# Kernel tuning notes

Measured on AMD Instinct MI355X. Metric: run time of the kernel, lower is better.

## Reference

```python
"""Bidirectional hybrid encoder layer (Hymba-style parallel head groups).

One combined input projection feeds two token mixers that read the same
(post-normalised) residual stream:
  * differential attention (Diff-Transformer) with symmetric ALiBi, 8 heads,
    swept over 128-query blocks;
  * order-2 Hyena gated long convolution with bidirectional implicit filters
    (forward + backward, each of length L = SEQ) applied via FFT.
Both group outputs are normalised, concatenated and mapped by one output
projection, followed by a dense squared-ReLU MLP. DeepNorm post-LN residuals.

Inputs: x (BATCH, SEQ, D_MODEL) float32 plus per-layer parameters stacked on a
leading DEPTH axis. Output: (BATCH, SEQ, D_MODEL).
"""
import math
import jax, jax.numpy as jnp
from jax import lax
import numpy as np

D_MODEL = 2048
BATCH = 8
SEQ = 2048
DEPTH = 1

MIX_WIDTH = D_MODEL
ATTN_WIDTH = MIX_WIDTH // 2
HYENA_WIDTH = MIX_WIDTH - ATTN_WIDTH
N_HEADS = 8
HEAD_DIM = ATTN_WIDTH // N_HEADS // 2
V_HEAD_DIM = 2 * HEAD_DIM
Q_BLOCK = 128
SHORT_CONV = 3
FILTER_EMB = 33
FILTER_HIDDEN = 64
DECAY_FAST = 0.3
DECAY_SLOW = 1.5
DECAY_TARGET = 1e-2
DECAY_SHIFT = 0.0
D_FF = 4 * D_MODEL
ALPHA = (2.0 * DEPTH) ** 0.25
BETA = (8.0 * DEPTH) ** -0.25
EPS = 1e-5
IN_COLS = 3 * ATTN_WIDTH + 3 * HYENA_WIDTH


def layer_norm(x, g, b):
    xf = x.astype(jnp.float32)
    mu = jnp.mean(xf, axis=-1, keepdims=True)
    var = jnp.mean(jnp.square(xf - mu), axis=-1, keepdims=True)
    y = (xf - mu) * lax.rsqrt(var + EPS) * g.astype(jnp.float32) + b.astype(jnp.float32)
    return y.astype(x.dtype)


def rms_norm(x, g):
    xf = x.astype(jnp.float32)
    y = xf * lax.rsqrt(jnp.mean(jnp.square(xf), axis=-1, keepdims=True) + EPS)
    return y * g.astype(jnp.float32)


def alibi_slopes(n_heads):
    return jnp.asarray(np.array([2.0 ** (-8.0 * (h + 1) / n_heads) for h in range(n_heads)], dtype=np.float32))


def diff_attention(q, k, v, lam, slopes):
    B, S = q.shape[0], q.shape[1]
    nb = S // Q_BLOCK
    scale = HEAD_DIM ** -0.5
    qb = jnp.moveaxis(q.reshape(B, nb, Q_BLOCK, N_HEADS, 2, HEAD_DIM), 1, 0)
    starts = jnp.arange(nb, dtype=jnp.int32) * Q_BLOCK
    key_pos = jnp.arange(S, dtype=jnp.int32)

    def block(args):
        q_i, start = args
        s = jnp.einsum("bqhcd,bkhcd->bhcqk", q_i, k, preferred_element_type=jnp.float32) * scale
        q_pos = start + jnp.arange(Q_BLOCK, dtype=jnp.int32)
        dist = jnp.abs(q_pos[:, None] - key_pos[None, :]).astype(jnp.float32)
        s = s - slopes[None, :, None, None, None] * dist[None, None, None]
        p = jax.nn.softmax(s, axis=-1)
        a = p[:, :, 0] - lam * p[:, :, 1]
        return jnp.einsum("bhqk,bkhe->bqhe", a.astype(v.dtype), v, preferred_element_type=jnp.float32)

    o = lax.map(block, (qb, starts))
    return jnp.moveaxis(o, 0, 1).reshape(B, S, N_HEADS, V_HEAD_DIM)


def hyena_filters(L, w1, b1, freq, w2, b2, w3):
    f32 = jnp.float32
    t = jnp.linspace(0.0, 1.0, L, dtype=f32)[:, None]
    bands = (FILTER_EMB - 1) // 2
    w = 2.0 * math.pi * jnp.arange(L, dtype=f32)[:, None] / L
    f = jnp.linspace(1e-4, bands - 1, bands, dtype=f32)[None, :]
    z = jnp.concatenate([t, jnp.cos(f * w), -jnp.sin(f * w)], axis=-1)
    fr = freq.astype(f32)
    h = jnp.sin(fr * (z @ w1.astype(f32) + b1.astype(f32)))
    h = jnp.sin(fr * (h @ w2.astype(f32) + b2.astype(f32)))
    h = h @ w3.astype(f32)
    max_decay = math.log(DECAY_TARGET) / DECAY_FAST
    min_decay = math.log(DECAY_TARGET) / DECAY_SLOW
    deltas = jnp.linspace(min_decay, max_decay, HYENA_WIDTH, dtype=f32)
    decay = jnp.exp(-t * jnp.abs(deltas)[None, :])
    h = h * (jnp.tile(decay, (1, 2)) + DECAY_SHIFT)
    return h[:, :HYENA_WIDTH], h[:, HYENA_WIDTH:]


def hyena_mixer(u, conv_w, conv_b, w1, b1, freq, w2, b2, w3, d_skip):
    L = u.shape[1]
    pad = SHORT_CONV // 2
    up = jnp.pad(u, ((0, 0), (pad, pad), (0, 0)))
    z = conv_b
    for j in range(SHORT_CONV):
        z = z + up[:, j:j + L] * conv_w[j]
    x1, x2, v = jnp.split(z, 3, axis=-1)
    hf, hb = hyena_filters(L, w1, b1, freq, w2, b2, w3)
    kern = jnp.concatenate([hf, jnp.zeros((1, HYENA_WIDTH), jnp.float32), hb[1:][::-1]], axis=0)
    n = 2 * L
    vg = (v * x2).astype(jnp.float32)
    y = jnp.fft.irfft(jnp.fft.rfft(vg, n=n, axis=1) * jnp.fft.rfft(kern, n=n, axis=0)[None], n=n, axis=1)[:, :L]
    y = y + vg * d_skip.astype(jnp.float32)
    return y * x1.astype(jnp.float32)


def setup_inputs(seed: int = 0) -> dict:
    key = jax.random.key(seed)
    ks = jax.random.split(key, 26)
    nrm = lambda k, s: jax.random.normal(k, s, dtype=jnp.float32)
    col_scale = np.ones((IN_COLS,), dtype=np.float32)
    col_scale[2 * ATTN_WIDTH:3 * ATTN_WIDTH] = BETA
    col_scale[3 * ATTN_WIDTH + 2 * HYENA_WIDTH:] = BETA
    return {
        "x": nrm(ks[0], (BATCH, SEQ, D_MODEL)),
        "w_in": nrm(ks[1], (DEPTH, D_MODEL, IN_COLS)) * (D_MODEL ** -0.5) * jnp.asarray(col_scale),
        "lambda_q1": nrm(ks[2], (DEPTH, HEAD_DIM)) * 0.1,
        "lambda_k1": nrm(ks[3], (DEPTH, HEAD_DIM)) * 0.1,
        "lambda_q2": nrm(ks[4], (DEPTH, HEAD_DIM)) * 0.1,
        "lambda_k2": nrm(ks[5], (DEPTH, HEAD_DIM)) * 0.1,
        "subln_g": 1.0 + 0.02 * nrm(ks[6], (DEPTH, V_HEAD_DIM)),
        "conv_w": nrm(ks[7], (DEPTH, SHORT_CONV, 3 * HYENA_WIDTH)) * (SHORT_CONV ** -0.5),
        "conv_b": 0.02 * nrm(ks[8], (DEPTH, 3 * HYENA_WIDTH)),
        "filt_w1": nrm(ks[9], (DEPTH, FILTER_EMB, FILTER_HIDDEN)) * (FILTER_EMB ** -0.5),
        "filt_b1": 0.1 * nrm(ks[10], (DEPTH, FILTER_HIDDEN)),
        "filt_freq": 1.0 + 0.01 * nrm(ks[11], (DEPTH, FILTER_HIDDEN)),
        "filt_w2": nrm(ks[12], (DEPTH, FILTER_HIDDEN, FILTER_HIDDEN)) * (FILTER_HIDDEN ** -0.5),
        "filt_b2": 0.1 * nrm(ks[13], (DEPTH, FILTER_HIDDEN)),
        "filt_w3": nrm(ks[14], (DEPTH, FILTER_HIDDEN, 2 * HYENA_WIDTH)) * (FILTER_HIDDEN ** -0.5) * 0.1,
        "hyena_skip": nrm(ks[15], (DEPTH, HYENA_WIDTH)),
        "hyena_gain": 1.0 + 0.02 * nrm(ks[16], (DEPTH, HYENA_WIDTH)),
        "w_out": nrm(ks[17], (DEPTH, MIX_WIDTH, D_MODEL)) * (MIX_WIDTH ** -0.5) * BETA,
        "ln1_g": 1.0 + 0.02 * nrm(ks[18], (DEPTH, D_MODEL)),
        "ln1_b": 0.02 * nrm(ks[19], (DEPTH, D_MODEL)),
        "w_ff1": nrm(ks[20], (DEPTH, D_MODEL, D_FF)) * (D_MODEL ** -0.5) * BETA,
        "w_ff2": nrm(ks[21], (DEPTH, D_FF, D_MODEL)) * (D_FF ** -0.5) * BETA,
        "ln2_g": 1.0 + 0.02 * nrm(ks[22], (DEPTH, D_MODEL)),
        "ln2_b": 0.02 * nrm(ks[23], (DEPTH, D_MODEL)),
    }


def reference(x, w_in, lambda_q1, lambda_k1, lambda_q2, lambda_k2, subln_g, conv_w, conv_b,
              filt_w1, filt_b1, filt_freq, filt_w2, filt_b2, filt_w3, hyena_skip, hyena_gain,
              w_out, ln1_g, ln1_b, w_ff1, w_ff2, ln2_g, ln2_b):
    B, S, _ = x.shape
    A = ATTN_WIDTH
    slopes = alibi_slopes(N_HEADS)
    for l in range(DEPTH):
        lam_init = 0.8 - 0.6 * math.exp(-0.3 * l)
        proj = jnp.einsum("bsd,dn->bsn", x, w_in[l])
        q = proj[..., :A].reshape(B, S, N_HEADS, 2, HEAD_DIM)
        k = proj[..., A:2 * A].reshape(B, S, N_HEADS, 2, HEAD_DIM)
        v = proj[..., 2 * A:3 * A].reshape(B, S, N_HEADS, V_HEAD_DIM)
        lam = (jnp.exp(jnp.sum(lambda_q1[l].astype(jnp.float32) * lambda_k1[l].astype(jnp.float32)))
               - jnp.exp(jnp.sum(lambda_q2[l].astype(jnp.float32) * lambda_k2[l].astype(jnp.float32)))
               + lam_init)
        att = diff_attention(q, k, v, lam, slopes)
        att = (rms_norm(att, subln_g[l]) * (1.0 - lam_init)).reshape(B, S, A).astype(x.dtype)
        hy = hyena_mixer(proj[..., 3 * A:], conv_w[l], conv_b[l], filt_w1[l], filt_b1[l], filt_freq[l],
                         filt_w2[l], filt_b2[l], filt_w3[l], hyena_skip[l])
        hy = rms_norm(hy, hyena_gain[l]).astype(x.dtype)
        mix = jnp.einsum("bsm,md->bsd", jnp.concatenate([att, hy], axis=-1), w_out[l])
        x = layer_norm(ALPHA * x + mix, ln1_g[l], ln1_b[l])
        h = jnp.square(jax.nn.relu(jnp.einsum("bsd,df->bsf", x, w_ff1[l])))
        x = layer_norm(ALPHA * x + jnp.einsum("bsf,fd->bsd", h, w_ff2[l]), ln2_g[l], ln2_b[l])
    return x
```

## Files before the change

### kernel.hip

```cpp
#include <hip/hip_runtime.h>
#include <hip/hip_cooperative_groups.h>
#include <cstdio>
#include <cstdint>
namespace cg = cooperative_groups;
namespace pg8 {
#define PG8_LAS __attribute__((address_space(3)))
typedef unsigned short bf16_t;
typedef short bf16x8 __attribute__((ext_vector_type(8)));
typedef float f32x4 __attribute__((ext_vector_type(4)));
typedef unsigned u32x4 __attribute__((ext_vector_type(4)));
constexpr int BM = 256, BK = 64, HALF = 128, HTB = HALF * BK * 2  , STAGE_BYTES = 8 * HTB, NXCD = 8, WGM = 8;

__host__ __device__ __forceinline__ int lds_byte(int r, int c) { const int st = (r >> 4) * 2 + (c >> 5), rr = r & 15, cc = c & 31, ob = rr * 64 + cc * 2; return st * 1024 + (ob ^ (((ob >> 9) & 1) << 5)); }
__host__ __device__ __forceinline__ void stage_rc(int b, int& R, int& C) { const int st = b / 1024, sb = b % 1024, swz = sb ^ (((sb >> 9) & 1) << 5); R = (st >> 1) * 16 + swz / 64; C = (st & 1) * 32 + (swz % 64) / 2; }
__host__ __device__ __forceinline__ int perm32(int rho) { const int n = rho >> 4, i = rho & 15; return 8 * (i >> 2) + 4 * n + (i & 3); }

struct Unit { int pm, pn; };
struct Gemm { const bf16_t* A; const bf16_t* Bt; int M, N, K; };

struct StaticOrder {
    int nM, nN, nwg, G, c;
    __host__ __device__ void init(int M, int N, int G_, int c_) { nM = M / BM; nN = N / BM; nwg = nM * nN; G = G_; c = c_; }
    __host__ __device__ bool next(int i, Unit& u) const {
        const long L = (long)i * G + c; if (L >= nwg) return false;
// ... 134 lines not shown
        }
        if constexpr (ALIGN_EPI) { if (wr == 0) PG8_BAR; }
        if constexpr (!Epi::AFTER_DRAIN) { E(acc, cur, wr, wc, fr, fq); S.done(cur); }
        if (!has_next) break;
#pragma unroll
        for (int a = 0; a < 2; ++a)
#pragma unroll
            for (int b = 0; b < 2; ++b)
#pragma unroll
                for (int m = 0; m < 4; ++m)
#pragma unroll
                    for (int n = 0; n < 2; ++n) acc[a][b][m][n] = (f32x4){0.f, 0.f, 0.f, 0.f};
        cur = nxt; cA = nA; cB = nB; ++ui;
        if constexpr (ALIGN_EPI) { if (wr == 1) PG8_BAR; }
    }
    PG8_WAIT_V(0);
    if constexpr (!ALIGN_EPI) { if (wr == 0) PG8_BAR; }
    PG8_BAR;
    if constexpr (Epi::AFTER_DRAIN) { E.fused(acc, cur, wr, wc, fr, fq, lds, wid, lane); S.done(cur); }
#undef PG8_SA
#undef PG8_SB
#undef PG8_STAGE
#undef PG8_LDA
#undef PG8_LDB
#undef PG8_MMA
#undef PG8_WAIT_V
#undef PG8_WAIT_L
#undef PG8_BAR
#undef PG8_SCHED
}
}
#define LAS __attribute__((address_space(3)))
typedef pg8::bf16_t bf16;
typedef unsigned u32x4 __attribute__((ext_vector_type(4)));
typedef unsigned u32x2 __attribute__((ext_vector_type(2)));
typedef float f32x4 __attribute__((ext_vector_type(4)));
typedef float f32x16 __attribute__((ext_vector_type(16)));
typedef short bf16x8 __attribute__((ext_vector_type(8)));
typedef short s16x4 __attribute__((ext_vector_type(4)));
constexpr int NWAVES = 8, NTHR = 512;
constexpr int DM = 2048, BATCH = 8, SEQ = 2048, M = BATCH * SEQ, INC = 6144, DFF = 8192, NCH = 1024;
constexpr float ALPHA = 1.189207115002721f;
constexpr float LN_EPS = 1e-5f, LOG2E = 1.4426950408889634f, QSCALE = 0.125f * LOG2E;
constexpr size_t MiB = 1u << 20;
constexpr size_t WS_WIN = 1 * MiB, WS_WOUT = 25 * MiB, WS_WFF1 = 33 * MiB, WS_WFF2 = 65 * MiB;
constexpr size_t WS_XB = 97 * MiB;
constexpr size_t WS_PROJ = 161 * MiB;
constexpr size_t WS_X1B = 353 * MiB;
constexpr size_t WS_YT = 353 * MiB, WS_VGT = 417 * MiB, WS_X1T = 449 * MiB, WS_FILT = 481 * MiB;
constexpr size_t WS_H = 97 * MiB;
constexpr size_t WS_END = 489 * MiB;
constexpr int LDS_BYTES = 131072;

__device__ __forceinline__ unsigned pk2(float lo, float hi) { return pg8::cvt_pk_bf16(lo, hi); }
__device__ __forceinline__ unsigned short f2bf(float f) { unsigned u = __builtin_bit_cast(unsigned, f); return (unsigned short)((u + 0x7fffu + ((u >> 16) & 1u)) >> 16); }
__device__ __forceinline__ float bflo(unsigned w) { return __uint_as_float(w << 16); }
__device__ __forceinline__ float bfhi(unsigned w) { return __uint_as_float(w & 0xffff0000u); }
__device__ __forceinline__ float wave_sum(float v) {
#pragma unroll
    for (int o = 1; o < 64; o <<= 1) v += __shfl_xor(v, o);
    return v;
}
__device__ __forceinline__ float half_swap_max(float v) { auto rr = __builtin_amdgcn_permlane32_swap(__float_as_uint(v), __float_as_uint(v), false, false); return fmaxf(__uint_as_float(rr[0]), __uint_as_float(rr[1])); }
__device__ __forceinline__ float half_swap_sum(float v) { auto rr = __builtin_amdgcn_permlane32_swap(__float_as_uint(v), __float_as_uint(v), false, false); return __uint_as_float(rr[0]) + __uint_as_float(rr[1]); }

struct Frame {
    LAS unsigned char* lds;
    int tid, lane, wave, vcu, G;
    const float *x, *w_in, *lq1, *lk1, *lq2, *lk2, *subg, *conv_w, *conv_b, *fw1, *fb1, *ffreq, *fw2, *fb2, *fw3, *hskip, *hgain, *w_out, *ln1g, *ln1b, *w_ff1, *w_ff2, *ln2g, *ln2b;
    float* out;
    bf16 *WinT, *WoutT, *Wff1T, *Wff2T, *xb, *mix, *proj, *x1b, *yT, *vgT, *x1T, *filt, *hbuf;
};

__device__ __forceinline__ void p0_transpose_item(const float* W, int K, int N, bf16* WT, LAS float* scr, int item, int lane) {
    const int nblk = N / 32, kb = item / nblk, nb = item % nblk, k0 = 64 * kb, n0 = 32 * nb;
#pragma unroll 8
    for (int i = 0; i < 32; ++i) { const int kk = 2 * i + (lane >> 5); scr[kk * 33 + (lane & 31)] = W[(size_t)(k0 + kk) * N + n0 + (lane & 31)]; }
    asm volatile("s_waitcnt lgkmcnt(0)" ::: "memory");
    const int c = lane & 7;
#pragma unroll
    for (int j = 0; j < 4; ++j) { const int n = (lane >> 3) + 8 * j; const LAS float* s = scr + (8 * c) * 33 + n;
        u32x4 o; o.x = pk2(s[0 * 33], s[1 * 33]); o.y = pk2(s[2 * 33], s[3 * 33]); o.z = pk2(s[4 * 33], s[5 * 33]); o.w = pk2(s[6 * 33], s[7 * 33]);
        *(u32x4*)(WT + (size_t)(n0 + n) * K + k0 + 8 * c) = o; }
    asm volatile("s_waitcnt lgkmcnt(0)" ::: "memory");
}
__device__ __forceinline__ void filter_item(Frame& F, int it) {
    LAS float* zs = (LAS float*)F.lds; LAS float* h1s = zs + 16 * 33; LAS float* h2s = h1s + 16 * 64;
    const int tid = F.tid, l0 = it * 16;
    for (int idx = tid; idx < 16 * 33; idx += NTHR) { const int r = idx / 33, e = idx - r * 33, l = l0 + r; float val;
        if (e == 0) val = (float)l / 2047.0f;
        else { const int j = (e - 1) & 15; const float f = 1e-4f + (float)j * ((15.0f - 1e-4f) / 15.0f); const float w = (6.283185307179586f * (float)l) / 2048.0f; const float a = f * w; val = (e <= 16) ? __cosf(a) : -__sinf(a); }
        zs[idx] = val; }
    __syncthreads();
    for (int idx = tid; idx < 1024; idx += NTHR) { const int r = idx >> 6, o = idx & 63; float a = F.fb1[o];
        for (int e = 0; e < 33; ++e) a += zs[r * 33 + e] * F.fw1[e * 64 + o];
        h1s[idx] = __sinf(F.ffreq[o] * a); }
    __syncthreads();
    for (int idx = tid; idx < 1024; idx += NTHR) { const int r = idx >> 6, o = idx & 63; float a = F.fb2[o];
        for (int e = 0; e < 64; ++e) a += h1s[r * 64 + e] * F.fw2[e * 64 + o];
        h2s[idx] = __sinf(F.ffreq[o] * a); }
    __syncthreads();
    const int n0 = tid * 4;
    f32x4 acc[16];
#pragma unroll
    for (int r = 0; r < 16; ++r) acc[r] = (f32x4){0.f, 0.f, 0.f, 0.f};
    for (int k = 0; k < 64; k += 4) {
        const f32x4 w0 = *(const f32x4*)(F.fw3 + (size_t)(k + 0) * 2048 + n0), w1 = *(const f32x4*)(F.fw3 + (size_t)(k + 1) * 2048 + n0),
                    w2 = *(const f32x4*)(F.fw3 + (size_t)(k + 2) * 2048 + n0), w3 = *(const f32x4*)(F.fw3 + (size_t)(k + 3) * 2048 + n0);
#pragma unroll
        for (int r = 0; r < 16; ++r) { const f32x4 hv = *(const LAS f32x4*)(h2s + r * 64 + k); acc[r] += w0 * hv.x + w1 * hv.y + w2 * hv.z + w3 * hv.w; }
    }
    const int ch0 = n0 & 1023; const bool fwd = n0 < 1024;
    const float DMIN = -3.0701134573253945f, DMAX = -15.350567286626972f;
#pragma unroll
    for (int e = 0; e < 4; ++e) { const int ch = ch0 + e; const float ad = fabsf(DMIN + (float)ch * ((DMAX - DMIN) / 1023.0f)); bf16* dst = F.filt + (size_t)ch * 4096;
#pragma unroll
        for (int r = 0; r < 16; ++r) { const int l = l0 + r; const float tl = (float)l / 2047.0f; const float val = acc[r][e] * __expf(-tl * ad);
            if (fwd) dst[2048 - l] = f2bf(val); else if (l >= 1) dst[2048 + l] = f2bf(val); }
        if (it == 0 && fwd) dst[0] = 0; }
    __syncthreads();
}
__device__ __forceinline__ void h1_item(Frame& F, int item) {
    const int cblk = item & 15, sblk = (item >> 4) & 31, b = item >> 9;
    const int tid = F.tid, s_l = tid >> 3, cg8 = tid & 7;
    const int s = sblk * 64 + s_l, c = cblk * 64 + cg8 * 8;
    const bf16* row = F.proj + ((size_t)(b * SEQ + s)) * INC + 3072 + c;
    float z[3][8];
#pragma unroll
    for (int a = 0; a < 3; ++a) { const bf16* p = row + a * 1024;
        u32x4 um = (u32x4){0u, 0u, 0u, 0u}, up = (u32x4){0u, 0u, 0u, 0u}; const u32x4 u0 = *(const u32x4*)p;
        if (s > 0) um = *(const u32x4*)(p - INC);
        if (s < SEQ - 1) up = *(const u32x4*)(p + INC);
        const float* cw = F.conv_w + a * 1024 + c; const float* cb = F.conv_b + a * 1024 + c;
#pragma unroll
        for (int e2 = 0; e2 < 4; ++e2) {
            const float m0 = bflo(um[e2]), m1 = bfhi(um[e2]), c0 = bflo(u0[e2]), c1 = bfhi(u0[e2]), p0 = bflo(up[e2]), p1 = bfhi(up[e2]);
            z[a][2 * e2]     = cb[2 * e2]     + m0 * cw[2 * e2]     + c0 * cw[3072 + 2 * e2]     + p0 * cw[6144 + 2 * e2];
            z[a][2 * e2 + 1] = cb[2 * e2 + 1] + m1 * cw[2 * e2 + 1] + c1 * cw[3072 + 2 * e2 + 1] + p1 * cw[6144 + 2 * e2 + 1]; } }
    LAS unsigned short* tv = (LAS unsigned short*)F.lds; LAS unsigned short* tx = tv + 64 * 66;
#pragma unroll
    for (int e = 0; e < 8; ++e) { tv[(cg8 * 8 + e) * 66 + s_l] = f2bf(z[2][e] * z[1][e]); tx[(cg8 * 8 + e) * 66 + s_l] = f2bf(z[0][e]); }
    __syncthreads();
    { const int c_l = tid >> 3, chunk = tid & 7;
      const LAS unsigned* pv = (const LAS unsigned*)(F.lds + c_l * 132 + chunk * 16); const LAS unsigned* px = (const LAS unsigned*)(F.lds + 64 * 132 + c_l * 132 + chunk * 16);
      u32x4 ov, ox; ov.x = pv[0]; ov.y = pv[1]; ov.z = pv[2]; ov.w = pv[3]; ox.x = px[0]; ox.y = px[1]; ox.z = px[2]; ox.w = px[3];
      const size_t go = ((size_t)((cblk * 64 + c_l) * 8 + b)) * 2048 + sblk * 64 + chunk * 8;
      *(u32x4*)(F.vgT + go) = ov; *(u32x4*)(F.x1T + go) = ox; }
    __syncthreads();
}
namespace att {
constexpr int KOFF = 0, VOFF = 32768, QOFF = 65536;
__device__ __forceinline__ int toff(int row, int ch) { return 256 * row + 16 * (ch ^ (((row & 3) << 2) | ((row >> 2) & 3))); }
#define MFMA32(a, b, c) __builtin_amdgcn_mfma_f32_32x32x16_bf16((a), (b), (c), 0, 0, 0)
__device__ __forceinline__ s16x4 vtr(const LAS unsigned char* p) { return __builtin_bit_cast(s16x4, __builtin_amdgcn_ds_read_tr16_b64_v4i16((LAS s16x4*)p)); }

__device__ __forceinline__ void attn_unit(LAS unsigned char* lds, const bf16* proj, bf16* mix, int b, int h, int qb, float lam, const float* subg) {
    const int tid = threadIdx.x, lane = tid & 63, r32 = lane & 31, hi = lane >> 5;
    const int wid = __builtin_amdgcn_readfirstlane(tid >> 6);
    const int c = wid & 1, qi = wid >> 1;
    const size_t rowbase = (size_t)b * SEQ;
    const int qpos = qb * 128 + qi * 32 + r32;
    bf16x8 qf[4];
    { const bf16* qg = proj + (rowbase + qpos) * INC + h * 128 + c * 64 + hi * 8;
#pragma unroll
      for (int d0 = 0; d0 < 4; ++d0) qf[d0] = *(const bf16x8*)(qg + d0 * 16); }
    const bf16* kvg = proj + rowbase * INC + 1024 + h * 128;
    size_t goff[2];
#pragma unroll
    for (int j = 0; j < 2; ++j) { const int row = 8 * wid + 4 * j + (lane >> 4); const int sw = ((lane >> 4) << 2) | ((2 * wid + j) & 3); goff[j] = (size_t)row * INC + 8 * ((lane & 15) ^ sw); }
#define ATT_STAGE(t_, buf_) do { const bf16* kt_ = kvg + (size_t)(t_) * 64 * INC; _Pragma("unroll") for (int j_ = 0; j_ < 2; ++j_) { \
        __builtin_amdgcn_global_load_lds((const unsigned*)(kt_ + goff[j_]), (LAS unsigned*)(lds + KOFF + (buf_) * 16384 + 256 * (8 * wid + 4 * j_)), 16, 0, 0); \
        __builtin_amdgcn_global_load_lds((const unsigned*)(kt_ + goff[j_] + 1024), (LAS unsigned*)(lds + VOFF + (buf_) * 16384 + 256 * (8 * wid + 4 * j_)), 16, 0, 0); } } while (0)
    ATT_STAGE(0, 0);
    asm volatile("s_waitcnt vmcnt(0)" ::: "memory");
    __syncthreads();
    const float sl2 = exp2f(-(float)(h + 1)) * LOG2E;
    const int swr = ((r32 & 3) << 2) | ((r32 >> 2) & 3);
    const LAS unsigned char* kbase = lds + KOFF + 256 * r32;
    const int i16 = lane & 15, g1 = (lane >> 4) & 1;
    int vaddr[4][2];
#pragma unroll
    for (int db = 0; db < 4; ++db)
#pragma unroll
        for (int sec = 0; sec < 2; ++sec) { const int swv = ((i16 >> 2) << 2) | (hi + 2 * sec); const int ch = 4 * db + 2 * g1 + ((i16 & 3) >> 1);
            vaddr[db][sec] = VOFF + 256 * (4 * hi + (i16 >> 2) + 8 * sec) + 16 * (ch ^ swv) + 8 * (i16 & 1); }
    f32x16 o[4];
#pragma unroll
    for (int db = 0; db < 4; ++db)
#pragma unroll
        for (int i = 0; i < 16; ++i) o[db][i] = 0.f;
    float mref = 0.f, lsum = 0.f;
    for (int t = 0; t < SEQ / 64; ++t) {
        const int buf = t & 1; const bool more = (t + 1 < SEQ / 64);
        if (more) ATT_STAGE(t + 1, buf ^ 1);
        f32x16 p[2];
#pragma unroll
        for (int kh = 0; kh < 2; ++kh) {
            const float basef = (float)(qpos - 64 * t - 32 * kh - 4 * hi);
            f32x16 acc;
#pragma unroll
            for (int i = 0; i < 16; ++i) { const float ti = basef - (float)((i & 3) + 8 * (i >> 2)); acc[i] = fmaf(-sl2, fabsf(ti), -mref); }
#pragma unroll
            for (int d0 = 0; d0 < 4; ++d0) { const int ch = c * 8 + d0 * 2 + hi;
                const bf16x8 kf = *(const LAS bf16x8*)(kbase + buf * 16384 + kh * 8192 + 16 * (ch ^ swr));
                acc = MFMA32(kf, qf[d0], acc); }
            p[kh] = acc;
        }
        float rm = fmaxf(p[0][0], p[1][0]);
#pragma unroll
        for (int i = 1; i < 16; ++i) rm = fmaxf(rm, fmaxf(p[0][i], p[1][i]));
        rm = half_swap_max(rm);
        if (t == 0 || __any(rm > 8.0f)) {
            const float delta = (t == 0) ? rm : fmaxf(rm, 0.f);
            mref += delta;
#pragma unroll
            for (int i = 0; i < 16; ++i) { p[0][i] -= delta; p[1][i] -= delta; }
            if (t != 0) { const float f = __builtin_amdgcn_exp2f(-delta); lsum *= f;
#pragma unroll
                for (int db = 0; db < 4; ++db) o[db] = o[db] * f; }
        }
        float sum = 0.f;
#pragma unroll
        for (int i = 0; i < 16; ++i) { p[0][i] = __builtin_amdgcn_exp2f(p[0][i]); p[1][i] = __builtin_amdgcn_exp2f(p[1][i]); sum += p[0][i] + p[1][i]; }
        lsum += sum;
        bf16x8 pfr[4];
#pragma unroll
        for (int kh = 0; kh < 2; ++kh)
#pragma unroll
            for (int sp = 0; sp < 2; ++sp) { u32x4 w; w.x = pk2(p[kh][8 * sp + 0], p[kh][8 * sp + 1]); w.y = pk2(p[kh][8 * sp + 2], p[kh][8 * sp + 3]); w.z = pk2(p[kh][8 * sp + 4], p[kh][8 * sp + 5]); w.w = pk2(p[kh][8 * sp + 6], p[kh][8 * sp + 7]);
                pfr[2 * kh + sp] = __builtin_bit_cast(bf16x8, w); }
#pragma unroll
        for (int db = 0; db < 4; ++db)
#pragma unroll
            for (int s = 0; s < 4; ++s) { const LAS unsigned char* vb = lds + buf * 16384 + 4096 * s;
                const s16x4 lo = vtr(vb + vaddr[db][0]), hi4 = vtr(vb + vaddr[db][1]);
                const bf16x8 vf = (bf16x8){lo[0], lo[1], lo[2], lo[3], hi4[0], hi4[1], hi4[2], hi4[3]};
                o[db] = MFMA32(vf, pfr[s], o[db]); }
        asm volatile("s_waitcnt vmcnt(0)" ::: "memory");
        __syncthreads();
    }
    const float lt = half_swap_sum(lsum);
    LAS float* xch = (LAS float*)(lds + QOFF + qi * 16384) + lane;
    if (c == 1) { const float inv = lam / lt;
#pragma unroll
        for (int db = 0; db < 4; ++db)
#pragma unroll
            for (int i = 0; i < 16; ++i) xch[(db * 16 + i) * 64] = o[db][i] * inv; }
    __syncthreads();
    if (c == 0) {
        const float inv = 1.0f / lt; float ss = 0.f;
#pragma unroll
        for (int db = 0; db < 4; ++db)
#pragma unroll
            for (int i = 0; i < 16; ++i) { const float v = o[db][i] * inv - xch[(db * 16 + i) * 64]; o[db][i] = v; ss += v * v; }
        ss = half_swap_sum(ss);
        const float rstd = (1.0f / sqrtf(ss * (1.0f / 128.0f) + LN_EPS)) * 0.8f;
        bf16* orow = mix + (rowbase + qpos) * DM + h * 128;
#pragma unroll
        for (int db = 0; db < 4; ++db)
#pragma unroll
            for (int g = 0; g < 4; ++g) { const int d = 32 * db + 8 * g + 4 * hi; const f32x4 gg = *(const f32x4*)(subg + d);
                u32x2 w; w.x = pk2(o[db][4 * g] * rstd * gg.x, o[db][4 * g + 1] * rstd * gg.y); w.y = pk2(o[db][4 * g + 2] * rstd * gg.z, o[db][4 * g + 3] * rstd * gg.w);
                *(u32x2*)(orow + d) = w; }
    }
    __syncthreads();
}
#undef ATT_STAGE
}

namespace hy {
constexpr int CPS = 8224, VGO = 8 * CPS, VGS = 4112, RSTG = VGO + 8 * VGS;
#define MFMA16(a, b, c) __builtin_amdgcn_mfma_f32_16x16x32_bf16((a), (b), (c), 0, 0, 0)
__device__ __forceinline__ void conv_unit(LAS unsigned char* lds, int c, const bf16* filt, const bf16* vgT, const bf16* x1T, bf16* yT, const float* dskip) {
    const int tid = threadIdx.x, lane = tid & 63; const int wid = __builtin_amdgcn_readfirstlane(tid >> 6);
    *(LAS u32x4*)(lds + RSTG + tid * 16) = *(const u32x4*)(filt + (size_t)c * 4096 + tid * 8);
#pragma unroll
    for (int k = 0; k < 4; ++k) { const int id = tid + 512 * k, bb = id >> 8, ch = id & 255; *(LAS u32x4*)(lds + VGO + bb * VGS + ch * 16) = *(const u32x4*)(vgT + ((size_t)(c * 8 + bb)) * 2048 + ch * 8); }
    __syncthreads();
    { const LAS unsigned short* R = (const LAS unsigned short*)(lds + RSTG);
      for (int id = tid; id < 8 * 513; id += NTHR) { const int sh = id / 513, m = id - sh * 513; const int n0 = 8 * m - sh; unsigned w[4];
#pragma unroll
          for (int jj = 0; jj < 4; ++jj) { const int na = n0 + 2 * jj, nb = na + 1; const unsigned lo = (na >= 0 && na < 4096) ? (unsigned)R[na] : 0u; const unsigned hi = (nb >= 0 && nb < 4096) ? (unsigned)R[nb] : 0u; w[jj] = lo | (hi << 16); }
          *(LAS u32x4*)(lds + sh * CPS + m * 16) = (u32x4){w[0], w[1], w[2], w[3]}; } }
    __syncthreads();
    const int i = lane & 15, kq = lane >> 4;
    f32x4 acc[16];
#pragma unroll
    for (int a = 0; a < 16; ++a) acc[a] = (f32x4){0.f, 0.f, 0.f, 0.f};
    const LAS unsigned char* abase = lds + (i & 7) * CPS + 16 * (256 - 32 * wid - (i >> 3) + kq - 30);
    const LAS unsigned char* bbase = lds + VGO + (i & 7) * VGS + 16 * kq;
    for (int sc = 0; sc < 4; ++sc) {
        bf16x8 bfr[16];
#pragma unroll
        for (int ci = 0; ci < 16; ++ci) bfr[ci] = *(const LAS bf16x8*)(bbase + 64 * (16 * sc + ci));
        const LAS unsigned char* ab = abase + 1024 * sc;
#pragma unroll
        for (int vv = 0; vv < 46; ++vv) {
            const bf16x8 af = *(const LAS bf16x8*)(ab + 32 * vv);
#pragma unroll
            for (int ci = 0; ci < 16; ++ci) { const int ai = 2 * ci - (vv - 15); if (ai >= 0 && ai < 16) acc[ai] = MFMA16(af, bfr[ci], acc[ai]); }
        }
    }
    if (i < 8) {
        const float dsk = dskip[c];
#pragma unroll
        for (int ai = 0; ai < 16; ++ai) { const int t = 16 * (16 * wid + ai) + 4 * kq;
            const u32x2 vg = *(const LAS u32x2*)(lds + VGO + i * VGS + 2 * t); const u32x2 x1 = *(const u32x2*)(x1T + ((size_t)(c * 8 + i)) * 2048 + t);
            const float y0 = (acc[ai][0] + bflo(vg.x) * dsk) * bflo(x1.x), y1 = (acc[ai][1] + bfhi(vg.x) * dsk) * bfhi(x1.x), y2 = (acc[ai][2] + bflo(vg.y) * dsk) * bflo(x1.y), y3 = (acc[ai][3] + bfhi(vg.y) * dsk) * bfhi(x1.y);
            u32x2 w; w.x = pk2(y0, y1); w.y = pk2(y2, y3); *(u32x2*)(yT + ((size_t)(c * 8 + i)) * 2048 + t) = w; }
    }
    __syncthreads();
}
}

__device__ __forceinline__ void h3_item(Frame& F, int item) {
    constexpr int RS = 2064;
    const int b = item >> 6, t0 = (item & 63) * 32, tid = F.tid;
#pragma unroll
    for (int k = 0; k < 8; ++k) { const int id = tid + 512 * k, c = id >> 2, chunk = id & 3;
        const u32x4 v = *(const u32x4*)(F.yT + ((size_t)(c * 8 + b)) * 2048 + t0 + chunk * 8);
        LAS unsigned char* base = F.lds + (chunk * 8) * RS + c * 2;
        *(LAS unsigned short*)(base + 0 * RS) = (unsigned short)(v.x & 0xffffu); *(LAS unsigned short*)(base + 1 * RS) = (unsigned short)(v.x >> 16);
        *(LAS unsigned short*)(base + 2 * RS) = (unsigned short)(v.y & 0xffffu); *(LAS unsigned short*)(base + 3 * RS) = (unsigned short)(v.y >> 16);
        *(LAS unsigned short*)(base + 4 * RS) = (unsigned short)(v.z & 0xffffu); *(LAS unsigned short*)(base + 5 * RS) = (unsigned short)(v.z >> 16);
        *(LAS unsigned short*)(base + 6 * RS) = (unsigned short)(v.w & 0xffffu); *(LAS unsigned short*)(base + 7 * RS) = (unsigned short)(v.w >> 16); }
    __syncthreads();
    const int t_l = tid >> 4, cgp = tid & 15;
    u32x4 d[8]; float ss = 0.f;
#pragma unroll
    for (int k = 0; k < 8; ++k) { d[k] = *(const LAS u32x4*)(F.lds + t_l * RS + (16 * k + cgp) * 16);
#pragma unroll
        for (int e = 0; e < 4; ++e) { const float a = bflo(d[k][e]), bq = bfhi(d[k][e]); ss += a * a + bq * bq; } }
    ss += __shfl_xor(ss, 1); ss += __shfl_xor(ss, 2); ss += __shfl_xor(ss, 4); ss += __shfl_xor(ss, 8);
    const float rstd = 1.0f / sqrtf(ss * (1.0f / 1024.0f) + LN_EPS);
    bf16* orow = F.mix + ((size_t)(b * SEQ + t0 + t_l)) * DM + 1024;
#pragma unroll
    for (int k = 0; k < 8; ++k) { const int c0 = (16 * k + cgp) * 8; const f32x4 g0 = *(const f32x4*)(F.hgain + c0), g1 = *(const f32x4*)(F.hgain + c0 + 4);
        u32x4 w; w.x = pk2(bflo(d[k].x) * rstd * g0.x, bfhi(d[k].x) * rstd * g0.y); w.y = pk2(bflo(d[k].y) * rstd * g0.z, bfhi(d[k].y) * rstd * g0.w);
        w.z = pk2(bflo(d[k].z) * rstd * g1.x, bfhi(d[k].z) * rstd * g1.y); w.w = pk2(bflo(d[k].w) * rstd * g1.z, bfhi(d[k].w) * rstd * g1.w);
        *(u32x4*)(orow + c0) = w; }
    __syncthreads();
}
__device__ __forceinline__ void ln_rows(Frame& F, float* buf, const float* g, const float* bt, bf16* ob) {
    const int gw = blockIdx.x * NWAVES + F.wave, NGW = F.G * NWAVES;
    for (int m = gw; m < M; m += NGW) {
        f32x4* row = (f32x4*)(buf + (size_t)m * DM) + F.lane;
        f32x4 v[8]; float s = 0.f;
#pragma unroll
        for (int j = 0; j < 8; ++j) { v[j] = row[64 * j]; s += (v[j].x + v[j].y) + (v[j].z + v[j].w); }
        const float mean = wave_sum(s) * (1.0f / DM); float s2 = 0.f;
#pragma unroll
        for (int j = 0; j < 8; ++j) { v[j] = v[j] - mean; s2 += (v[j].x * v[j].x + v[j].y * v[j].y) + (v[j].z * v[j].z + v[j].w * v[j].w); }
        const float rstd = 1.0f / sqrtf(wave_sum(s2) * (1.0f / DM) + LN_EPS);
#pragma unroll
        for (int j = 0; j < 8; ++j) { const f32x4 gg = ((const f32x4*)g)[F.lane + 64 * j], bb = ((const f32x4*)bt)[F.lane + 64 * j]; const f32x4 y = v[j] * rstd * gg + bb; row[64 * j] = y;
            if (ob) { u32x2 w; w.x = pk2(y.x, y.y); w.y = pk2(y.z, y.w); *((u32x2*)(ob + (size_t)m * DM) + F.lane + 64 * j) = w; } }
    }
}
struct Args { const float* in[24]; float* out; unsigned char* ws; int ph_lo, ph_hi; };
constexpr int N_PHASES = 10;
__global__ void __launch_bounds__(NTHR, 2) hymba_fwd(Args args) {
    extern __shared__ __attribute__((aligned(16))) unsigned char lds_raw[];
    Frame F;
    F.lds = (LAS unsigned char*)lds_raw;
    F.tid = threadIdx.x; F.lane = F.tid & 63; F.wave = __builtin_amdgcn_readfirstlane(F.tid >> 6);
    F.G = gridDim.x; { const int bx = blockIdx.x; F.vcu = (F.G % 8 == 0) ? (bx % 8) * (F.G / 8) + bx / 8 : bx; }
    unsigned char* ws = args.ws;
    F.x = args.in[0]; F.w_in = args.in[1]; F.lq1 = args.in[2]; F.lk1 = args.in[3]; F.lq2 = args.in[4]; F.lk2 = args.in[5]; F.subg = args.in[6]; F.conv_w = args.in[7]; F.conv_b = args.in[8];
    F.fw1 = args.in[9]; F.fb1 = args.in[10]; F.ffreq = args.in[11]; F.fw2 = args.in[12]; F.fb2 = args.in[13]; F.fw3 = args.in[14]; F.hskip = args.in[15]; F.hgain = args.in[16];
    F.w_out = args.in[17]; F.ln1g = args.in[18]; F.ln1b = args.in[19]; F.w_ff1 = args.in[20]; F.w_ff2 = args.in[21]; F.ln2g = args.in[22]; F.ln2b = args.in[23]; F.out = args.out;
    F.WinT = (bf16*)(ws + WS_WIN); F.WoutT = (bf16*)(ws + WS_WOUT); F.Wff1T = (bf16*)(ws + WS_WFF1); F.Wff2T = (bf16*)(ws + WS_WFF2);
    F.xb = (bf16*)(ws + WS_XB); F.mix = (bf16*)(ws + WS_XB); F.proj = (bf16*)(ws + WS_PROJ); F.x1b = (bf16*)(ws + WS_X1B); F.yT = (bf16*)(ws + WS_YT);
    F.vgT = (bf16*)(ws + WS_VGT); F.x1T = (bf16*)(ws + WS_X1T); F.filt = (bf16*)(ws + WS_FILT); F.hbuf = (bf16*)(ws + WS_H);
    const int lo = args.ph_lo, hi = args.ph_hi;
#ifndef PHMASK
#define PHMASK 0x3ff
#endif
#define IN(k) ((((PHMASK) >> (k)) & 1) && lo <= (k) && (k) < hi)
#ifndef REPMASK
#define REPMASK 0
#endif
#define REP(k) for (int rep_ = 0; rep_ < ((((REPMASK) >> (k)) & 1) ? 2 : 1); ++rep_)
#define SEAM(k) do { if (IN(k) && IN((k) + 1)) cg::this_grid().sync(); } while (0)

    if (IN(0)) REP(0) {
        { LAS float* scr = (LAS float*)(F.lds + F.wave * 8704);
          const int gw = F.vcu * NWAVES + F.wave, NGW = F.G * NWAVES;
          constexpr int I_IN = (DM / 64) * (INC / 32), I_OUT = (DM / 64) * (DM / 32), I_F1 = (DM / 64) * (DFF / 32), I_F2 = (DFF / 64) * (DM / 32);
          for (int it = gw; it < I_IN + I_OUT + I_F1 + I_F2; it += NGW) { int r = it;
              if (r < I_IN) { p0_transpose_item(F.w_in, DM, INC, F.WinT, scr, r, F.lane); continue; } r -= I_IN;
              if (r < I_OUT) { p0_transpose_item(F.w_out, DM, DM, F.WoutT, scr, r, F.lane); continue; } r -= I_OUT;
              if (r < I_F1) { p0_transpose_item(F.w_ff1, DM, DFF, F.Wff1T, scr, r, F.lane); continue; } r -= I_F1;
              p0_transpose_item(F.w_ff2, DFF, DM, F.Wff2T, scr, r, F.lane); } }
        __syncthreads();
        for (int it = blockIdx.x; it < SEQ / 16; it += F.G) filter_item(F, it);
        { const size_t nchunk = (size_t)M * DM / 8; const f32x4* x4 = (const f32x4*)F.x; u32x4* xo = (u32x4*)F.xb;
          for (size_t ch = (size_t)blockIdx.x * NTHR + F.tid; ch < nchunk; ch += (size_t)F.G * NTHR) { const f32x4 a = x4[2 * ch], b = x4[2 * ch + 1]; u32x4 o; o.x = pk2(a.x, a.y); o.y = pk2(a.z, a.w); o.z = pk2(b.x, b.y); o.w = pk2(b.z, b.w); xo[ch] = o; } }
    }
    SEAM(0);
    if (IN(1)) REP(1) {
        pg8::Gemm g{F.xb, F.WinT, M, INC, DM}; pg8::StaticOrder S; S.init(M, INC, F.G, (int)blockIdx.x);
        pg8::EpiBf16<0> E{F.proj, INC, 1024, QSCALE};
        pg8::gemm_phase<pg8::EpiBf16<0>, pg8::StaticOrder, true, true>(F.lds, g, S, E);
    }
    SEAM(1);
    if (IN(2)) REP(2) { for (int it = blockIdx.x; it < 4096; it += F.G) h1_item(F, it); }
    SEAM(2);
    if (IN(3)) REP(3) {
        float sa = F.lq1[F.lane] * F.lk1[F.lane], sb = F.lq2[F.lane] * F.lk2[F.lane]; sa = wave_sum(sa); sb = wave_sum(sb);
        const float lam = __expf(sa) - __expf(sb) + 0.2f;
#ifndef NO_ATT
        for (int u = F.vcu; u < 1024; u += F.G) att::attn_unit(F.lds, F.proj, F.mix, u >> 7, (u >> 4) & 7, u & 15, lam, F.subg);
#endif
#ifndef NO_HY
        for (int c = F.vcu; c < NCH; c += F.G) hy::conv_unit(F.lds, c, F.filt, F.vgT, F.x1T, F.yT, F.hskip);
#endif
    }
    SEAM(3);
    if (IN(4)) REP(4) { for (int it = blockIdx.x; it < 512; it += F.G) h3_item(F, it); }
    SEAM(4);
    if (IN(5)) REP(5) {
        pg8::Gemm g{F.mix, F.WoutT, M, DM, DM}; pg8::StaticOrder S; S.init(M, DM, F.G, (int)blockIdx.x);
        pg8::EpiResF32 E{F.x, F.out, DM, ALPHA};
        pg8::gemm_phase<pg8::EpiResF32, pg8::StaticOrder, true, true>(F.lds, g, S, E);
    }
    SEAM(5);
    if (IN(6)) ln_rows(F, F.out, F.ln1g, F.ln1b, F.x1b);
    SEAM(6);
    if (IN(7)) REP(7) {
        pg8::Gemm g{F.x1b, F.Wff1T, M, DFF, DM}; pg8::StaticOrder S; S.init(M, DFF, F.G, (int)blockIdx.x);
        pg8::EpiBf16<2> E{F.hbuf, DFF, 0, 1.f};
        pg8::gemm_phase<pg8::EpiBf16<2>, pg8::StaticOrder, true, true>(F.lds, g, S, E);
    }
    SEAM(7);
    if (IN(8)) {
        pg8::Gemm g{F.hbuf, F.Wff2T, M, DM, DFF}; pg8::StaticOrder S; S.init(M, DM, F.G, (int)blockIdx.x);
        pg8::EpiResF32 E{F.out, F.out, DM, ALPHA};
        pg8::gemm_phase<pg8::EpiResF32, pg8::StaticOrder, true, true>(F.lds, g, S, E);
    }
    SEAM(8);
    if (IN(9)) ln_rows(F, F.out, F.ln2g, F.ln2b, nullptr);
#undef IN
#undef SEAM
}

#ifndef MK_N_LAUNCHES
#define MK_N_LAUNCHES 1
#endif
extern "C" void kernel_launch(void* const* d_in, const int* in_sizes, int n_in, void* d_out, int out_size, void* d_ws, size_t ws_size, hipStream_t stream) {
    static int grid = 0;
    if (grid == 0) {
        if (n_in != 24 || in_sizes[0] != M * DM || out_size != M * DM || ws_size < WS_END) { fprintf(stderr, "kernel_launch: unexpected problem shape (n_in %d, in0 %d, out %d, ws %zu); nothing launched\n", n_in, n_in > 0 ? in_sizes[0] : -1, out_size, ws_size); grid = -1; return; }
        int dev = 0, cus = 0, per_cu = 0;
        if (hipGetDevice(&dev) != hipSuccess || hipDeviceGetAttribute(&cus, hipDeviceAttributeMultiprocessorCount, dev) != hipSuccess) { grid = -1; return; }
        if (hipFuncSetAttribute((const void*)hymba_fwd, hipFuncAttributeMaxDynamicSharedMemorySize, LDS_BYTES) != hipSuccess) { fprintf(stderr, "kernel_launch: hipFuncSetAttribute failed\n"); grid = -1; return; }
        if (hipOccupancyMaxActiveBlocksPerMultiprocessor(&per_cu, (const void*)hymba_fwd, NTHR, LDS_BYTES) != hipSuccess || per_cu < 1) { fprintf(stderr, "kernel_launch: occupancy query says %d blocks per CU\n", per_cu); per_cu = 1; }
        (void)hipGetLastError();
        grid = cus * per_cu;
    }
    if (grid < 0) return;
    Args a{};
    for (int i = 0; i < 24; ++i) a.in[i] = (const float*)d_in[i];
    a.out = (float*)d_out; a.ws = (unsigned char*)d_ws;
#if MK_N_LAUNCHES == 1
    a.ph_lo = 0; a.ph_hi = N_PHASES;
    void* kargs[] = {&a};
    const hipError_t e = hipLaunchCooperativeKernel((const void*)hymba_fwd, dim3(grid), dim3(NTHR), kargs, LDS_BYTES, stream);
    if (e != hipSuccess) fprintf(stderr, "kernel_launch: cooperative launch failed: %s (grid %d)\n", hipGetErrorString(e), grid);
#else
    for (int p = 0; p < N_PHASES; ++p) { a.ph_lo = p; a.ph_hi = p + 1; hipLaunchKernelGGL(hymba_fwd, dim3(grid), dim3(NTHR), LDS_BYTES, stream, a); }
#endif
}
```

Before: 2.303 ms.

## Triple-buffer attention K/V tiles with split-wave prefetch and hand-scheduled softmax asm

The attention unit moves from double to triple buffering of K/V tiles in LDS, prefetching two tiles ahead. The eight waves are split into two groups that issue their global-to-LDS loads at different points in the loop, and the full vmcnt(0) wait per iteration is replaced by a partial-count waitcnt plus barrier. The wave-to-(c,qi) mapping changes, and the ALiBi bias, max, sum and bf16 pack are rewritten as inline asm (max3, fma with abs, s_nop scheduling hints). Together these aim to hide load latency and trim VALU work in the softmax. The costs are more LDS use (three 32KB slots overlapping the old Q exchange region) and fragile hand-written waitcnt logic. REP_ATT/REP_HY repeat macros are also added for profiling.

```diff
diff --git a/kernel.hip b/kernel.hip
--- a/kernel.hip
+++ b/kernel.hip
@@ -310,14 +310,25 @@
 constexpr int KOFF = 0, VOFF = 32768, QOFF = 65536;
 __device__ __forceinline__ int toff(int row, int ch) { return 256 * row + 16 * (ch ^ (((row & 3) << 2) | ((row >> 2) & 3))); }
 #define MFMA32(a, b, c) __builtin_amdgcn_mfma_f32_32x32x16_bf16((a), (b), (c), 0, 0, 0)
+__device__ __forceinline__ void glds16(const void* gsrc, unsigned lds_dst) { unsigned keep;
+    asm volatile("s_mov_b32 %0, m0\n\ts_mov_b32 m0, %2\n\ts_nop 0\n\tglobal_load_lds_dwordx4 %1, off\n\ts_mov_b32 m0, %0" : "=&s"(keep) : "v"(gsrc), "s"(lds_dst) : "memory"); }
+__device__ __forceinline__ float a_add(float a, float b) { float r; asm("v_add_f32_e32 %0, %1, %2" : "=v"(r) : "v"(a), "v"(b)); return r; }
+__device__ __forceinline__ float a_sub(float a, float b) { float r; asm("v_sub_f32_e32 %0, %1, %2" : "=v"(r) : "v"(a), "v"(b)); return r; }
+__device__ __forceinline__ float a_max3(float a, float b, float c) { float r; asm("v_max3_f32 %0, %1, %2, %3" : "=v"(r) : "v"(a), "v"(b), "v"(c)); return r; }
+__device__ __forceinline__ float a_bias(float nsl2, float t, float negm) { float r; asm("v_fma_f32 %0, %1, |%2|, %3" : "=v"(r) : "v"(nsl2), "v"(t), "v"(negm)); return r; }
+typedef float f32x2_t __attribute__((ext_vector_type(2))); typedef __bf16 bf16x2_t __attribute__((ext_vector_type(2)));
+__device__ __forceinline__ unsigned cvtpk_m(float lo, float hi) { f32x2_t v = {lo, hi}; bf16x2_t b = __builtin_convertvector(v, bf16x2_t); return __builtin_bit_cast(unsigned, b); }
+template <int K> __device__ __forceinline__ float a_subk(float b) { float r; asm("v_subrev_f32_e32 %0, %1, %2" : "=v"(r) : "n"(__builtin_bit_cast(int, (float)K)), "v"(b)); return r; }
+#define ATT_WAIT_BAR(N) asm volatile("s_waitcnt vmcnt(" #N ") lgkmcnt(0)\n\ts_barrier" ::: "memory")
 __device__ __forceinline__ s16x4 vtr(const LAS unsigned char* p) { return __builtin_bit_cast(s16x4, __builtin_amdgcn_ds_read_tr16_b64_v4i16((LAS s16x4*)p)); }
 
 __device__ __forceinline__ void attn_unit(LAS unsigned char* lds, const bf16* proj, bf16* mix, int b, int h, int qb, float lam, const float* subg) {
     const int tid = threadIdx.x, lane = tid & 63, r32 = lane & 31, hi = lane >> 5;
     const int wid = __builtin_amdgcn_readfirstlane(tid >> 6);
-    const int c = wid & 1, qi = wid >> 1;
+    const int c = wid >> 2, qi = wid & 3; const bool grpB = (wid >= 4);
     const size_t rowbase = (size_t)b * SEQ;
     const int qpos = qb * 128 + qi * 32 + r32;
+    constexpr int NT = SEQ / 64, SLOT = 32768, VO = 16384;
     bf16x8 qf[4];
     { const bf16* qg = proj + (rowbase + qpos) * INC + h * 128 + c * 64 + hi * 8;
 #pragma unroll
@@ -326,79 +337,95 @@
     size_t goff[2];
 #pragma unroll
     for (int j = 0; j < 2; ++j) { const int row = 8 * wid + 4 * j + (lane >> 4); const int sw = ((lane >> 4) << 2) | ((2 * wid + j) & 3); goff[j] = (size_t)row * INC + 8 * ((lane & 15) ^ sw); }
-#define ATT_STAGE(t_, buf_) do { const bf16* kt_ = kvg + (size_t)(t_) * 64 * INC; _Pragma("unroll") for (int j_ = 0; j_ < 2; ++j_) { \
-        __builtin_amdgcn_global_load_lds((const unsigned*)(kt_ + goff[j_]), (LAS unsigned*)(lds + KOFF + (buf_) * 16384 + 256 * (8 * wid + 4 * j_)), 16, 0, 0); \
-        __builtin_amdgcn_global_load_lds((const unsigned*)(kt_ + goff[j_] + 1024), (LAS unsigned*)(lds + VOFF + (buf_) * 16384 + 256 * (8 * wid + 4 * j_)), 16, 0, 0); } } while (0)
-    ATT_STAGE(0, 0);
+    const unsigned lds0 = (unsigned)(uintptr_t)lds;
+#define ATT_STAGE(t_, slot_) do { const int tt_ = (t_) < NT ? (t_) : NT - 1; const bf16* kt_ = kvg + (size_t)tt_ * 64 * INC; _Pragma("unroll") for (int j_ = 0; j_ < 2; ++j_) { \
+        const unsigned d_ = (unsigned)__builtin_amdgcn_readfirstlane((int)(lds0 + (unsigned)((slot_) * SLOT + 256 * (8 * wid + 4 * j_)))); \
+        glds16(kt_ + goff[j_], d_); glds16(kt_ + goff[j_] + 1024, d_ + VO); } } while (0)
+    ATT_STAGE(0, 0); ATT_STAGE(1, 1);
     asm volatile("s_waitcnt vmcnt(0)" ::: "memory");
     __syncthreads();
+    if (grpB) ATT_WAIT_BAR(0);
     const float sl2 = exp2f(-(float)(h + 1)) * LOG2E;
     const int swr = ((r32 & 3) << 2) | ((r32 >> 2) & 3);
-    const LAS unsigned char* kbase = lds + KOFF + 256 * r32;
+    const LAS unsigned char* kbase = lds + 256 * r32;
     const int i16 = lane & 15, g1 = (lane >> 4) & 1;
     int vaddr[4][2];
 #pragma unroll
     for (int db = 0; db < 4; ++db)
 #pragma unroll
         for (int sec = 0; sec < 2; ++sec) { const int swv = ((i16 >> 2) << 2) | (hi + 2 * sec); const int ch = 4 * db + 2 * g1 + ((i16 & 3) >> 1);
-            vaddr[db][sec] = VOFF + 256 * (4 * hi + (i16 >> 2) + 8 * sec) + 16 * (ch ^ swv) + 8 * (i16 & 1); }
+            vaddr[db][sec] = VO + 256 * (4 * hi + (i16 >> 2) + 8 * sec) + 16 * (ch ^ swv) + 8 * (i16 & 1); }
     f32x16 o[4];
 #pragma unroll
     for (int db = 0; db < 4; ++db)
 #pragma unroll
         for (int i = 0; i < 16; ++i) o[db][i] = 0.f;
     float mref = 0.f, lsum = 0.f;
-    for (int t = 0; t < SEQ / 64; ++t) {
-        const int buf = t & 1; const bool more = (t + 1 < SEQ / 64);
-        if (more) ATT_STAGE(t + 1, buf ^ 1);
+    int s0 = 0, s1 = 1, s2 = 2;
+    for (int t = 0; t < NT; ++t) {
+        if (grpB) ATT_STAGE(t + 2, s2);
         f32x16 p[2];
+        const float nsl2 = -sl2, negm = -mref;
 #pragma unroll
         for (int kh = 0; kh < 2; ++kh) {
             const float basef = (float)(qpos - 64 * t - 32 * kh - 4 * hi);
             f32x16 acc;
-#pragma unroll
-            for (int i = 0; i < 16; ++i) { const float ti = basef - (float)((i & 3) + 8 * (i >> 2)); acc[i] = fmaf(-sl2, fabsf(ti), -mref); }
+#define ATT_CI(i) acc[i] = a_bias(nsl2, a_subk<((i) & 3) + 8 * ((i) >> 2)>(basef), negm)
+            ATT_CI(0); ATT_CI(1); ATT_CI(2); ATT_CI(3); ATT_CI(4); ATT_CI(5); ATT_CI(6); ATT_CI(7); ATT_CI(8); ATT_CI(9); ATT_CI(10); ATT_CI(11); ATT_CI(12); ATT_CI(13); ATT_CI(14); ATT_CI(15);
+#undef ATT_CI
+            asm volatile("s_nop 1" : "+v"(acc));
 #pragma unroll
             for (int d0 = 0; d0 < 4; ++d0) { const int ch = c * 8 + d0 * 2 + hi;
-                const bf16x8 kf = *(const LAS bf16x8*)(kbase + buf * 16384 + kh * 8192 + 16 * (ch ^ swr));
+                const bf16x8 kf = *(const LAS bf16x8*)(kbase + s0 * SLOT + kh * 8192 + 16 * (ch ^ swr));
                 acc = MFMA32(kf, qf[d0], acc); }
             p[kh] = acc;
         }
-        float rm = fmaxf(p[0][0], p[1][0]);
-#pragma unroll
-        for (int i = 1; i < 16; ++i) rm = fmaxf(rm, fmaxf(p[0][i], p[1][i]));
+        asm volatile("s_nop 15\n\ts_nop 7" : "+v"(p[0]), "+v"(p[1]));
+        float rm;
+        { float ra = a_max3(p[0][0], p[0][1], p[1][0]), rb = a_max3(p[0][2], p[0][3], p[1][1]); ra = a_max3(ra, p[1][2], p[1][3]);
+#pragma unroll
+          for (int i = 4; i < 16; i += 4) { ra = a_max3(ra, p[0][i], p[0][i + 1]); rb = a_max3(rb, p[0][i + 2], p[0][i + 3]); ra = a_max3(ra, p[1][i], p[1][i + 1]); rb = a_max3(rb, p[1][i + 2], p[1][i + 3]); }
+          rm = fmaxf(ra, rb); }
         rm = half_swap_max(rm);
         if (t == 0 || __any(rm > 8.0f)) {
             const float delta = (t == 0) ? rm : fmaxf(rm, 0.f);
             mref += delta;
 #pragma unroll
-            for (int i = 0; i < 16; ++i) { p[0][i] -= delta; p[1][i] -= delta; }
+            for (int i = 0; i < 16; ++i) { p[0][i] = a_sub(p[0][i], delta); p[1][i] = a_sub(p[1][i], delta); }
             if (t != 0) { const float f = __builtin_amdgcn_exp2f(-delta); lsum *= f;
 #pragma unroll
                 for (int db = 0; db < 4; ++db) o[db] = o[db] * f; }
         }
-        float sum = 0.f;
-#pragma unroll
-        for (int i = 0; i < 16; ++i) { p[0][i] = __builtin_amdgcn_exp2f(p[0][i]); p[1][i] = __builtin_amdgcn_exp2f(p[1][i]); sum += p[0][i] + p[1][i]; }
-        lsum += sum;
+        { float sa = 0.f, sb = 0.f;
+#pragma unroll
+          for (int i = 0; i < 16; ++i) { p[0][i] = __builtin_amdgcn_exp2f(p[0][i]); p[1][i] = __builtin_amdgcn_exp2f(p[1][i]); }
+          asm volatile("s_nop 0" : "+v"(p[0]), "+v"(p[1]));
+#pragma unroll
+          for (int i = 0; i < 16; ++i) { sa = a_add(sa, p[0][i]); sb = a_add(sb, p[1][i]); }
+          lsum = a_add(lsum, a_add(sa, sb)); }
         bf16x8 pfr[4];
 #pragma unroll
         for (int kh = 0; kh < 2; ++kh)
 #pragma unroll
-            for (int sp = 0; sp < 2; ++sp) { u32x4 w; w.x = pk2(p[kh][8 * sp + 0], p[kh][8 * sp + 1]); w.y = pk2(p[kh][8 * sp + 2], p[kh][8 * sp + 3]); w.z = pk2(p[kh][8 * sp + 4], p[kh][8 * sp + 5]); w.w = pk2(p[kh][8 * sp + 6], p[kh][8 * sp + 7]);
+            for (int sp = 0; sp < 2; ++sp) { u32x4 w; w.x = cvtpk_m(p[kh][8 * sp + 0], p[kh][8 * sp + 1]); w.y = cvtpk_m(p[kh][8 * sp + 2], p[kh][8 * sp + 3]); w.z = cvtpk_m(p[kh][8 * sp + 4], p[kh][8 * sp + 5]); w.w = cvtpk_m(p[kh][8 * sp + 6], p[kh][8 * sp + 7]);
                 pfr[2 * kh + sp] = __builtin_bit_cast(bf16x8, w); }
+        ATT_WAIT_BAR(4);
+        if (!grpB) ATT_STAGE(t + 2, s2);
 #pragma unroll
         for (int db = 0; db < 4; ++db)
 #pragma unroll
-            for (int s = 0; s < 4; ++s) { const LAS unsigned char* vb = lds + buf * 16384 + 4096 * s;
+            for (int s = 0; s < 4; ++s) { const LAS unsigned char* vb = lds + s0 * SLOT + 4096 * s;
                 const s16x4 lo = vtr(vb + vaddr[db][0]), hi4 = vtr(vb + vaddr[db][1]);
                 const bf16x8 vf = (bf16x8){lo[0], lo[1], lo[2], lo[3], hi4[0], hi4[1], hi4[2], hi4[3]};
                 o[db] = MFMA32(vf, pfr[s], o[db]); }
-        asm volatile("s_waitcnt vmcnt(0)" ::: "memory");
-        __syncthreads();
-    }
+        ATT_WAIT_BAR(4);
+        { const int tmp = s0; s0 = s1; s1 = s2; s2 = tmp; }
+    }
+    if (!grpB) ATT_WAIT_BAR(0);
+    asm volatile("s_waitcnt vmcnt(0)" ::: "memory");
+    __syncthreads();
     const float lt = half_swap_sum(lsum);
-    LAS float* xch = (LAS float*)(lds + QOFF + qi * 16384) + lane;
+    LAS float* xch = (LAS float*)(lds + qi * 16384) + lane;
     if (c == 1) { const float inv = lam / lt;
 #pragma unroll
         for (int db = 0; db < 4; ++db)
@@ -567,11 +594,17 @@
     if (IN(3)) REP(3) {
         float sa = F.lq1[F.lane] * F.lk1[F.lane], sb = F.lq2[F.lane] * F.lk2[F.lane]; sa = wave_sum(sa); sb = wave_sum(sb);
         const float lam = __expf(sa) - __expf(sb) + 0.2f;
+#ifndef REP_ATT
+#define REP_ATT 1
+#endif
+#ifndef REP_HY
+#define REP_HY 1
+#endif
 #ifndef NO_ATT
-        for (int u = F.vcu; u < 1024; u += F.G) att::attn_unit(F.lds, F.proj, F.mix, u >> 7, (u >> 4) & 7, u & 15, lam, F.subg);
+        for (int ra_ = 0; ra_ < REP_ATT; ++ra_) for (int u = F.vcu; u < 1024; u += F.G) att::attn_unit(F.lds, F.proj, F.mix, u >> 7, (u >> 4) & 7, u & 15, lam, F.subg);
 #endif
 #ifndef NO_HY
-        for (int c = F.vcu; c < NCH; c += F.G) hy::conv_unit(F.lds, c, F.filt, F.vgT, F.x1T, F.yT, F.hskip);
+        for (int rh_ = 0; rh_ < REP_HY; ++rh_) for (int c = F.vcu; c < NCH; c += F.G) hy::conv_unit(F.lds, c, F.filt, F.vgT, F.x1T, F.yT, F.hskip);
 #endif
     }
     SEAM(3);
```

Result: no change. 2.297 ms (-0.3%).
